# Optimization experiments

Measured on AMD Instinct MI355X. Metric: run time of the kernel, lower is better.

Reference implementation:

```python
"""Hybrid bidirectional encoder layer with sandwich RMSNorm, applied with one shared set of weights to two request batches.

Per layer:
  h = RMSNorm(x)
  proj = h @ w_in -> [q_A | k_A | v_A | q_B | k_B | v_B | gate_A | gate_B]
  mixer A: dense bidirectional GQA, per-head RMS-normalised q/k, 2-D axial rotary (row = t // GRID_W, col = t % GRID_W), swept in 128-query blocks
  mixer B: windowed bidirectional GQA (|q - k| <= 128) with learned per-head sink logit, banded 128-query blocks, 1-D rotary (theta 10000, full head dim)
  merged = sigmoid(gate_A) * (o_A @ w_branch_a) + sigmoid(gate_B) * (o_B @ w_branch_b); mix = merged @ w_out
  x = x + RMSNorm(mix)
  h = RMSNorm(x); ffn = (gelu(a) * b) @ w_down with [a | b] = centred depthwise conv3(h @ w_up)
  x = x + RMSNorm(ffn)

Inputs: x_prompt (BATCH, SEQ, D_MODEL), x_sample (DEC_BATCH, DEC_SEQ, D_MODEL), weights with leading DEPTH axis.
Outputs: (y_prompt (BATCH, SEQ, D_MODEL), y_sample (DEC_BATCH, DEC_SEQ, D_MODEL)).
"""
import jax
import jax.numpy as jnp
from jax import lax

D_MODEL = 2048
BATCH = 4
SEQ = 8192
DEPTH = 1
DEC_BATCH = 8
DEC_SEQ = 2048

HEAD_DIM = 128
N_HEADS_A = D_MODEL // 256
N_KV_A = max(1, N_HEADS_A // 4)
GROUP_A = N_HEADS_A // N_KV_A
N_HEADS_B = D_MODEL // 256
N_KV_B = max(1, N_HEADS_B // 4)
GROUP_B = N_HEADS_B // N_KV_B
Q_WIDTH_A = N_HEADS_A * HEAD_DIM
KV_WIDTH_A = N_KV_A * HEAD_DIM
Q_WIDTH_B = N_HEADS_B * HEAD_DIM
KV_WIDTH_B = N_KV_B * HEAD_DIM
IN_COLS = Q_WIDTH_A + 2 * KV_WIDTH_A + Q_WIDTH_B + 2 * KV_WIDTH_B + 2 * D_MODEL
D_FF = ((8 * D_MODEL // 3 + 255) // 256) * 256
CONV_WIDTH = 3
BLOCK_Q = 128
WINDOW = 128
GRID_W = 64
ROPE_THETA = 10000.0
EPS = 1e-6


def rms_norm(x, gain):
    xf = x.astype(jnp.float32)
    xf = xf * lax.rsqrt(jnp.mean(xf * xf, axis=-1, keepdims=True) + EPS)
    return (xf * gain.astype(jnp.float32)).astype(x.dtype)


def rope_cos_sin(pos, dim):
    inv_freq = ROPE_THETA ** (-jnp.arange(0, dim, 2, dtype=jnp.float32) / dim)
    ang = pos.astype(jnp.float32)[:, None] * inv_freq[None, :]
    ang = jnp.concatenate([ang, ang], axis=-1)
    return jnp.cos(ang), jnp.sin(ang)


def apply_rope(x, cos, sin):
    half = x.shape[-1] // 2
    xf = x.astype(jnp.float32)
    rot = jnp.concatenate([-xf[..., half:], xf[..., :half]], axis=-1)
    return (xf * cos[None, :, None, :] + rot * sin[None, :, None, :]).astype(x.dtype)


def apply_axial_rope(x, cos_r, sin_r, cos_c, sin_c):
    h = HEAD_DIM // 2
    return jnp.concatenate([apply_rope(x[..., :h], cos_r, sin_r),
                            apply_rope(x[..., h:], cos_c, sin_c)], axis=-1)


def dense_attention(q, k, v):
    B, S, Hkv, G, Dh = q.shape
    nb = S // BLOCK_Q
    qb = q.reshape(B, nb, BLOCK_Q, Hkv, G, Dh).transpose(1, 0, 2, 3, 4, 5)
    scale = Dh ** -0.5

    def one_block(qi):
        s = jnp.einsum('bqhgd,bkhd->bhgqk', qi, k, preferred_element_type=jnp.float32) * scale
        p = jax.nn.softmax(s, axis=-1)
        return jnp.einsum('bhgqk,bkhd->bqhgd', p.astype(v.dtype), v)

    o = lax.map(one_block, qb)
    return o.transpose(1, 0, 2, 3, 4, 5).reshape(B, S, Hkv * G * Dh)


def windowed_attention(q, k, v, sink):
    B, S, Hkv, G, Dh = q.shape
    nb = S // BLOCK_Q
    span = BLOCK_Q + 2 * WINDOW
    kp = jnp.pad(k, ((0, 0), (WINDOW, WINDOW), (0, 0), (0, 0)))
    vp = jnp.pad(v, ((0, 0), (WINDOW, WINDOW), (0, 0), (0, 0)))
    a = jnp.arange(BLOCK_Q)[:, None]
    b = jnp.arange(span)[None, :]
    band = (b >= a) & (b <= a + 2 * WINDOW)
    qb = q.reshape(B, nb, BLOCK_Q, Hkv, G, Dh).transpose(1, 0, 2, 3, 4, 5)
    sink_l = sink.astype(jnp.float32).reshape(Hkv, G)[None, :, :, None, None]
    scale = Dh ** -0.5

    def one_block(args):
        i, qi = args
        start = i * BLOCK_Q
        ki = lax.dynamic_slice_in_dim(kp, start, span, axis=1)
        vi = lax.dynamic_slice_in_dim(vp, start, span, axis=1)
        key_pos = start - WINDOW + jnp.arange(span)
        valid = band & ((key_pos >= 0) & (key_pos < S))[None, :]
        s = jnp.einsum('bqhgd,bkhd->bhgqk', qi, ki, preferred_element_type=jnp.float32) * scale
        s = jnp.where(valid, s, -jnp.inf)
        m = jnp.maximum(jnp.max(s, axis=-1, keepdims=True), sink_l)
        p = jnp.exp(s - m)
        p = p / (jnp.sum(p, axis=-1, keepdims=True) + jnp.exp(sink_l - m))
        return jnp.einsum('bhgqk,bkhd->bqhgd', p.astype(vi.dtype), vi)

    o = lax.map(one_block, (jnp.arange(nb), qb))
    return o.transpose(1, 0, 2, 3, 4, 5).reshape(B, S, Hkv * G * Dh)


def token_mixer(h, w_in, q_norm_a, k_norm_a, sink_b, w_branch_a, w_branch_b, w_out):
    B, S, _ = h.shape
    rows = S // GRID_W
    t = jnp.arange(S, dtype=jnp.int32)
    row_pos = jnp.repeat(jnp.arange(rows, dtype=jnp.int32), GRID_W)
    col_pos = jnp.tile(jnp.arange(GRID_W, dtype=jnp.int32), rows)
    cos_r, sin_r = rope_cos_sin(row_pos, HEAD_DIM // 2)
    cos_c, sin_c = rope_cos_sin(col_pos, HEAD_DIM // 2)
    cos_t, sin_t = rope_cos_sin(t, HEAD_DIM)

    proj = h @ w_in
    sizes = (Q_WIDTH_A, KV_WIDTH_A, KV_WIDTH_A, Q_WIDTH_B, KV_WIDTH_B, KV_WIDTH_B, D_MODEL, D_MODEL)
    offsets = [sum(sizes[:i]) for i in range(1, len(sizes))]
    qa, ka, va, qb, kb, vb, gate_a, gate_b = jnp.split(proj, offsets, axis=-1)

    qa = rms_norm(qa.reshape(B, S, N_HEADS_A, HEAD_DIM), q_norm_a)
    ka = rms_norm(ka.reshape(B, S, N_KV_A, HEAD_DIM), k_norm_a)
    qa = apply_axial_rope(qa, cos_r, sin_r, cos_c, sin_c)
    ka = apply_axial_rope(ka, cos_r, sin_r, cos_c, sin_c)
    va = va.reshape(B, S, N_KV_A, HEAD_DIM)
    o_a = dense_attention(qa.reshape(B, S, N_KV_A, GROUP_A, HEAD_DIM), ka, va)

    qb = apply_rope(qb.reshape(B, S, N_HEADS_B, HEAD_DIM), cos_t, sin_t)
    kb = apply_rope(kb.reshape(B, S, N_KV_B, HEAD_DIM), cos_t, sin_t)
    vb = vb.reshape(B, S, N_KV_B, HEAD_DIM)
    o_b = windowed_attention(qb.reshape(B, S, N_KV_B, GROUP_B, HEAD_DIM), kb, vb, sink_b)

    merged = jax.nn.sigmoid(gate_a) * (o_a @ w_branch_a) + jax.nn.sigmoid(gate_b) * (o_b @ w_branch_b)
    return merged @ w_out


def channel_mixer(h, w_up, conv_w, conv_b, w_down):
    S = h.shape[1]
    up = h @ w_up
    pad = CONV_WIDTH // 2
    up_p = jnp.pad(up, ((0, 0), (pad, pad), (0, 0)))
    conv = conv_b
    for j in range(CONV_WIDTH):
        conv = conv + up_p[:, j:j + S] * conv_w[j]
    a, b = jnp.split(conv, 2, axis=-1)
    return (jax.nn.gelu(a, approximate=True) * b) @ w_down


def run_trunk(x, norm_pre_mix, w_in, q_norm_a, k_norm_a, sink_b, w_branch_a, w_branch_b, w_out,
              norm_post_mix, norm_pre_ffn, w_up, conv_w, conv_b, w_down, norm_post_ffn):
    for l in range(DEPTH):
        h = rms_norm(x, norm_pre_mix[l])
        mix = token_mixer(h, w_in[l], q_norm_a[l], k_norm_a[l], sink_b[l],
                          w_branch_a[l], w_branch_b[l], w_out[l])
        x = x + rms_norm(mix, norm_post_mix[l])
        h = rms_norm(x, norm_pre_ffn[l])
        ffn = channel_mixer(h, w_up[l], conv_w[l], conv_b[l], w_down[l])
        x = x + rms_norm(ffn, norm_post_ffn[l])
    return x


def setup_inputs(seed: int = 0) -> dict:
    key = jax.random.key(seed)
    ks = jax.random.split(key, 17)
    f32 = jnp.float32

    def dense(k, shape, fan_in):
        return jax.random.normal(k, shape, f32) * fan_in ** -0.5

    def gain(k, n):
        return 1.0 + 0.05 * jax.random.normal(k, (DEPTH, n), f32)

    return {
        'x_prompt': jax.random.normal(ks[0], (BATCH, SEQ, D_MODEL), f32),
        'x_sample': jax.random.normal(ks[1], (DEC_BATCH, DEC_SEQ, D_MODEL), f32),
        'norm_pre_mix': gain(ks[2], D_MODEL),
        'w_in': dense(ks[3], (DEPTH, D_MODEL, IN_COLS), D_MODEL),
        'q_norm_a': gain(ks[4], HEAD_DIM),
        'k_norm_a': gain(ks[5], HEAD_DIM),
        'sink_b': 0.5 * jax.random.normal(ks[6], (DEPTH, N_HEADS_B), f32),
        'w_branch_a': dense(ks[7], (DEPTH, Q_WIDTH_A, D_MODEL), Q_WIDTH_A),
        'w_branch_b': dense(ks[8], (DEPTH, Q_WIDTH_B, D_MODEL), Q_WIDTH_B),
        'w_out': dense(ks[9], (DEPTH, D_MODEL, D_MODEL), D_MODEL),
        'norm_post_mix': gain(ks[10], D_MODEL),
        'norm_pre_ffn': gain(ks[11], D_MODEL),
        'w_up': dense(ks[12], (DEPTH, D_MODEL, 2 * D_FF), D_MODEL),
        'conv_w': dense(ks[13], (DEPTH, CONV_WIDTH, 2 * D_FF), CONV_WIDTH),
        'conv_b': 0.02 * jax.random.normal(ks[14], (DEPTH, 2 * D_FF), f32),
        'w_down': dense(ks[15], (DEPTH, D_FF, D_MODEL), D_FF),
        'norm_post_ffn': gain(ks[16], D_MODEL),
    }


def reference(x_prompt, x_sample, norm_pre_mix, w_in, q_norm_a, k_norm_a, sink_b, w_branch_a,
              w_branch_b, w_out, norm_post_mix, norm_pre_ffn, w_up, conv_w, conv_b, w_down,
              norm_post_ffn):
    y_prompt = run_trunk(x_prompt, norm_pre_mix, w_in, q_norm_a, k_norm_a, sink_b, w_branch_a,
                         w_branch_b, w_out, norm_post_mix, norm_pre_ffn, w_up, conv_w, conv_b,
                         w_down, norm_post_ffn)
    y_sample = run_trunk(x_sample, norm_pre_mix, w_in, q_norm_a, k_norm_a, sink_b, w_branch_a,
                         w_branch_b, w_out, norm_post_mix, norm_pre_ffn, w_up, conv_w, conv_b,
                         w_down, norm_post_ffn)
    return (y_prompt, y_sample)
```

## Files before the change

kernel.hip:

```cpp
#define SD_DENSE 1
#define SD_WIN 1
#define P4_ALIGN true
#define WGM_P4 6
#include <hip/hip_runtime.h>
#include <hip/hip_cooperative_groups.h>
#include <hip/hip_bf16.h>
#include <cstdio>
#include <cstdint>
#include <cmath>
namespace cg = cooperative_groups;

constexpr int NTOK = 49152, NPROMPT = 32768, DM = 2048, NIN = 7168, DFF = 5632, NUP = 11264;
constexpr int MT_UP = 194, NPAD = 254 * (MT_UP - 1) + 256 + 2;
constexpr size_t WS_TOKMAP = 131072;
constexpr float RMS_EPS = 1e-6f;
constexpr size_t MiB = 1u << 20;
constexpr size_t WS_COST = 1 * MiB, WS_SINT = 3 * MiB, WS_AX = 5 * MiB;
constexpr size_t WS_WIN = 6 * MiB, WS_WA = 34 * MiB, WS_WB = 38 * MiB, WS_WOUT = 42 * MiB, WS_WUP = 50 * MiB, WS_WDOWN = 94 * MiB;
constexpr size_t WS_SSQ = 116 * MiB;
constexpr size_t WS_H = 124 * MiB;
constexpr size_t WS_OA = 124 * MiB, WS_OB = 220 * MiB;
constexpr size_t WS_QA = 320 * MiB, WS_KA = 416 * MiB, WS_VA = 440 * MiB, WS_QB = 464 * MiB, WS_KB = 560 * MiB, WS_VB = 584 * MiB, WS_GA = 608 * MiB, WS_GB = 800 * MiB;
constexpr size_t WS_MIX = 512 * MiB;
constexpr size_t WS_X1A = 848 * MiB, WS_X1B = 6 * MiB; constexpr int X1_SPLIT = 45056;
// ... 341 lines not shown
        for (int a = 0; a < 2; ++a)
#pragma unroll
            for (int b = 0; b < 2; ++b)
#pragma unroll
                for (int m = 0; m < 4; ++m)
#pragma unroll
                    for (int n = 0; n < 2; ++n) acc[a][b][m][n] = (f32x4){0.f, 0.f, 0.f, 0.f};
        }
        cur = nxt; cA = nA; cB = nB; ++ui;
        if constexpr (ALIGN_EPI) { if (wr == 1) PG8_BAR; }
    }
    PG8_WAIT_V(0);
    if constexpr (!ALIGN_EPI) { if (wr == 0) PG8_BAR; }
    PG8_BAR;
    if constexpr (Epi::AFTER_DRAIN) { E.fused(acc, cur, wr, wc, fr, fq, lds, wid, lane); S.done(cur); }
#undef PG8_SA
#undef PG8_SB
#undef PG8_STAGE
#undef PG8_LDA
#undef PG8_LDB
#undef PG8_MMA
#undef PG8_WAIT_V
#undef PG8_WAIT_L
#undef PG8_BAR
#undef PG8_SCHED
}
}
namespace att {
using bf16 = __hip_bfloat16;
constexpr int D = 128, NW = 8, QBLK = 32, KVBLK = 64;
constexpr float SCALE = 0.088388347648318440f;
constexpr float THR = 8.f;
constexpr int LDQ = 1024, LDK = 256, LDO = 1024;
constexpr size_t SHM_V = KVBLK * D * 2, SHM_K = KVBLK * D * 2, SHM_ATTN = 2 * SHM_V + 2 * SHM_K + NW * 64 * 4;
using bf16x8 = __attribute__((ext_vector_type(8))) short;
using s16x4  = __attribute__((ext_vector_type(4))) short;
using f32x16 = __attribute__((ext_vector_type(16))) float;
using u32x4  = __attribute__((ext_vector_type(4))) unsigned;
#define KSWZ(row, colB) ((row) * 256 + ((colB) ^ (((row) & 7) << 4)))
#define SBAR() __builtin_amdgcn_sched_barrier(0)
__device__ __forceinline__ int crow(int r, int hi) { return (r & 3) + 8 * (r >> 2) + 4 * hi; }
__device__ __forceinline__ unsigned cvtpk(float lo, float hi) { unsigned r; asm volatile("v_cvt_pk_bf16_f32 %0, %1, %2" : "=v"(r) : "v"(lo), "v"(hi)); return r; }
template <bool WIN>
__device__ __forceinline__ void partialSM(f32x16& p0, f32x16& p1, float& m_reg, float& mn, float& alpha, int mb) {
  constexpr float C = SCALE * 1.4426950408889634f;
  if (WIN) {
#pragma unroll
    for (int r = 0; r < 16; ++r) { const int d0 = mb + (r & 3) + 8 * (r >> 2);
      if ((unsigned)(d0 + 128) > 256u) p0[r] = -1e30f;
      if ((unsigned)(d0 + 160) > 256u) p1[r] = -1e30f; }
  }
  float pmax = p0[0]; for (int r = 1; r < 16; ++r) pmax = fmaxf(pmax, p0[r]); for (int r = 0; r < 16; ++r) pmax = fmaxf(pmax, p1[r]);
  { auto rr = __builtin_amdgcn_permlane32_swap(__float_as_uint(pmax), __float_as_uint(pmax), false, false);
    pmax = fmaxf(__uint_as_float(rr[0]), __uint_as_float(rr[1])); }
  if (__builtin_expect(__all(pmax - m_reg <= THR / SCALE), 1)) { mn = m_reg; alpha = 1.f; }
  else { mn = fmaxf(m_reg, pmax); alpha = __builtin_amdgcn_exp2f((m_reg - mn) * C); m_reg = mn; }
  float mnC = -mn * C;
  for (int r = 0; r < 16; ++r) p0[r] = fmaf(p0[r], C, mnC); for (int r = 0; r < 16; ++r) p1[r] = fmaf(p1[r], C, mnC);
  for (int r = 0; r < 16; ++r) p0[r] = __builtin_amdgcn_exp2f(p0[r]);
}
__device__ __forceinline__ void finishSM(f32x16& p0, f32x16& p1, float alpha, float& l_reg, bf16x8& pa0, bf16x8& pa1, bf16x8& pa2, bf16x8& pa3) {
  for (int r = 0; r < 16; ++r) p1[r] = __builtin_amdgcn_exp2f(p1[r]);
  float ps = 0; for (int r = 0; r < 16; ++r) ps += p0[r]; for (int r = 0; r < 16; ++r) ps += p1[r];
  { auto rr = __builtin_amdgcn_permlane32_swap(__float_as_uint(ps), __float_as_uint(ps), false, false);
    ps = __uint_as_float(rr[0]) + __uint_as_float(rr[1]); }
  l_reg = l_reg * alpha + ps;
#define PK4(P, BASE, OUT) do { unsigned a0 = cvtpk(P[BASE + 0], P[BASE + 1]), a1 = cvtpk(P[BASE + 2], P[BASE + 3]);   \
// ... 5 lines not shown
}
__device__ __forceinline__ void qkt(f32x16& p0, f32x16& p1, const bf16* Ks, const bf16x8* qr, int r32, int hi) {
  p0 = f32x16{}; p1 = f32x16{};
  for (int d0 = 0; d0 < 8; ++d0) { int cb = (d0 * 16 + hi * 8) * 2;
    bf16x8 b0 = *reinterpret_cast<const bf16x8*>((const char*)Ks + KSWZ(r32, cb));
    bf16x8 b1 = *reinterpret_cast<const bf16x8*>((const char*)Ks + KSWZ(32 + r32, cb));
    p0 = __builtin_amdgcn_mfma_f32_32x32x16_bf16(b0, qr[d0], p0, 0, 0, 0);
    p1 = __builtin_amdgcn_mfma_f32_32x32x16_bf16(b1, qr[d0], p1, 0, 0, 0); }
}
__device__ __forceinline__ int v_st(int k, int c) { const int kk = (k & ~0xC) | ((k & 4) << 1) | ((k & 8) >> 1); return ((kk >> 3) * 4 + (c >> 5)) * 512 + ((kk & 7) * 32 + (c & 31)) * 2; }
__device__ __forceinline__ int v_rd_base(int lane) { return ((lane & 3) << 3) | (((lane >> 2) & 3) << 6) | (((lane >> 4) & 1) << 5) | (((lane >> 5) & 1) << 8); }
constexpr int v_rd_off(int d0, int ks, int half) { return d0 * 512 + ks * 4096 + half * 2048; }
template <int OFF> __device__ __forceinline__ s16x4 tr_read(int vb) {
  s16x4 r; asm volatile("ds_read_b64_tr_b16 %0, %1 offset:%2" : "=&v"(r) : "v"(vb), "i"(OFF) : "memory"); return r;
}
template <int D0> __device__ __forceinline__ void pv_one(f32x16& od, int vb, bf16x8 pa0, bf16x8 pa1, bf16x8 pa2, bf16x8 pa3) {
  const s16x4 l0 = tr_read<v_rd_off(D0, 0, 0)>(vb), h0 = tr_read<v_rd_off(D0, 0, 1)>(vb), l1 = tr_read<v_rd_off(D0, 1, 0)>(vb), h1 = tr_read<v_rd_off(D0, 1, 1)>(vb);
  const s16x4 l2 = tr_read<v_rd_off(D0, 2, 0)>(vb), h2 = tr_read<v_rd_off(D0, 2, 1)>(vb), l3 = tr_read<v_rd_off(D0, 3, 0)>(vb), h3 = tr_read<v_rd_off(D0, 3, 1)>(vb);
  asm volatile("s_waitcnt lgkmcnt(0)" ::: "memory"); SBAR();
#define PK(L, H) (bf16x8){L[0], L[1], L[2], L[3], H[0], H[1], H[2], H[3]}
  od = __builtin_amdgcn_mfma_f32_32x32x16_bf16(pa0, PK(l0, h0), od, 0, 0, 0);
  od = __builtin_amdgcn_mfma_f32_32x32x16_bf16(pa1, PK(l1, h1), od, 0, 0, 0);
  od = __builtin_amdgcn_mfma_f32_32x32x16_bf16(pa2, PK(l2, h2), od, 0, 0, 0);
  od = __builtin_amdgcn_mfma_f32_32x32x16_bf16(pa3, PK(l3, h3), od, 0, 0, 0);
#undef PK
}
__device__ __forceinline__ void pv_d0(f32x16* o, int vb, bf16x8 pa0, bf16x8 pa1, bf16x8 pa2, bf16x8 pa3) {
  pv_one<0>(o[0], vb, pa0, pa1, pa2, pa3); pv_one<1>(o[1], vb, pa0, pa1, pa2, pa3); pv_one<2>(o[2], vb, pa0, pa1, pa2, pa3); pv_one<3>(o[3], vb, pa0, pa1, pa2, pa3);
}
template <bool WIN, int SDEPTH>
__device__ __forceinline__ void attn_unit(const bf16* __restrict__ Qb, const bf16* __restrict__ Kh, const bf16* __restrict__ Vh, bf16* __restrict__ Ob, int NT, char* lds, int dk0, float sink) {
  int tid_ = threadIdx.x; asm volatile("" : "+v"(tid_));
  const int tid = tid_, wid = tid >> 6, lane = tid & 63, r32 = lane & 31, hi = lane >> 5;
  bf16* V_lds = (bf16*)lds; bf16* K_lds = (bf16*)(lds + 2 * SHM_V);
  float* ws = (float*)(lds + 2 * SHM_V + 2 * SHM_K) + wid * 64; float* li_l = ws; float* al_l = ws + 32;
  float m_reg = WIN ? sink * (1.0f / SCALE) : -1e30f, l_reg = WIN ? 1.f : 0.f; f32x16 o[4] = {}; bf16x8 qr[8];
  const int mb0 = dk0 + 4 * hi - (wid * QBLK + r32);
  const bf16* Qw = Qb + (long)(wid * QBLK + r32) * LDQ + hi * 8;
#pragma unroll
  for (int d0 = 0; d0 < 8; ++d0) qr[d0] = *reinterpret_cast<const bf16x8*>(Qw + d0 * 16);
  const int sr = tid >> 4, sc = (tid & 15) * 8, vst0 = v_st(sr, sc), vst1 = v_st(32 + sr, sc);
  const int vb0 = (int)(uintptr_t)V_lds + v_rd_base(lane);
  struct { bf16x8 vs0, vs1, ks0, ks1; } sr_[SDEPTH];
#define SLOAD(i, k0) do { sr_[i].vs0 = *reinterpret_cast<const bf16x8*>(&Vh[(long)((k0) + sr) * LDK + sc]); sr_[i].vs1 = *reinterpret_cast<const bf16x8*>(&Vh[(long)((k0) + 32 + sr) * LDK + sc]); \
    sr_[i].ks0 = *reinterpret_cast<const bf16x8*>(&Kh[(long)((k0) + sr) * LDK + sc]); sr_[i].ks1 = *reinterpret_cast<const bf16x8*>(&Kh[(long)((k0) + 32 + sr) * LDK + sc]); } while (0)
#define SWRITE(b, i) do { *(bf16x8*)((char*)V_lds + (b) * SHM_V + vst0) = sr_[i].vs0;          \
    *(bf16x8*)((char*)V_lds + (b) * SHM_V + vst1) = sr_[i].vs1; int kc = sc * 2;               \
    *(bf16x8*)((char*)K_lds + (b) * SHM_K + KSWZ(sr, kc)) = sr_[i].ks0;                       \
    *(bf16x8*)((char*)K_lds + (b) * SHM_K + KSWZ(32 + sr, kc)) = sr_[i].ks1; } while (0)
#define SWAIT() do { if constexpr (SDEPTH == 2) asm volatile("s_waitcnt vmcnt(4)" ::: "memory"); else asm volatile("s_waitcnt vmcnt(0)" ::: "memory"); } while (0)
#define RESC(a) do { if (__any((a) < 1.f)) { if (hi == 0) al_l[r32] = (a); asm volatile("s_waitcnt lgkmcnt(0)" ::: "memory"); \
    for (int d = 0; d < 4; ++d) for (int r = 0; r < 16; ++r) o[d][r] *= al_l[crow(r, hi)]; } } while (0)
  f32x16 pA0, pA1, pB0, pB1; float mnA, mnB, alA, alB; bf16x8 pa0, pa1, pa2, pa3;
  const int wq = __builtin_amdgcn_readfirstlane(wid) * QBLK;
#define NEED(j) (!WIN || ((64 * (j) + dk0 + 63 >= wq - 128) && (64 * (j) + dk0 <= wq + QBLK - 1 + 128)))
#define QKT(P0, P1, Ks, j) do { if (NEED(j)) qkt(P0, P1, Ks, qr, r32, hi); else { _Pragma("unroll") for (int r_ = 0; r_ < 16; ++r_) { P0[r_] = -1e30f; P1[r_] = -1e30f; } } } while (0)
#define PV(vb, j) do { if (NEED(j)) pv_d0(o, vb, pa0, pa1, pa2, pa3); } while (0)
  constexpr int SE = 0, SO = SDEPTH - 1;
  SLOAD(SE, 0); asm volatile("s_waitcnt vmcnt(0)" ::: "memory"); SWRITE(0, SE); __syncthreads();
  QKT(pA0, pA1, K_lds, 0); partialSM<WIN>(pA0, pA1, m_reg, mnA, alA, mb0);
  SLOAD(SO, KVBLK); if constexpr (SDEPTH == 2) { if (2 < NT) SLOAD(SE, 2 * KVBLK); }
  SWAIT(); SWRITE(1, SO); __syncthreads();
  for (int j = 1; j + 1 < NT; j += 2) {
    SBAR(); QKT(pB0, pB1, (bf16*)((char*)K_lds + SHM_K), j);
    finishSM(pA0, pA1, alA, l_reg, pa0, pa1, pa2, pa3); SBAR();
    SLOAD(SO, (j + SDEPTH) * KVBLK); SBAR();
    PV(vb0, j - 1);
    __syncthreads(); SWAIT(); SWRITE(0, SE);
    partialSM<WIN>(pB0, pB1, m_reg, mnB, alB, mb0 + 64 * j);
    RESC(alB); __syncthreads();
    SBAR(); QKT(pA0, pA1, K_lds, j + 1);
    finishSM(pB0, pB1, alB, l_reg, pa0, pa1, pa2, pa3); SBAR();
    if (SDEPTH == 1 || j + 3 < NT) SLOAD(SE, (j + 1 + SDEPTH) * KVBLK); SBAR();
    PV(vb0 + (int)SHM_V, j);
    __syncthreads(); SWAIT(); SWRITE(1, SO);
    partialSM<WIN>(pA0, pA1, m_reg, mnA, alA, mb0 + 64 * (j + 1));
    RESC(alA); __syncthreads();
  }
  SBAR(); QKT(pB0, pB1, (bf16*)((char*)K_lds + SHM_K), NT - 1);
  finishSM(pA0, pA1, alA, l_reg, pa0, pa1, pa2, pa3); SBAR();
  PV(vb0, NT - 2); partialSM<WIN>(pB0, pB1, m_reg, mnB, alB, mb0 + 64 * (NT - 1));
  __syncthreads(); RESC(alB);
  finishSM(pB0, pB1, alB, l_reg, pa0, pa1, pa2, pa3); SBAR();
  PV(vb0 + (int)SHM_V, NT - 1);
  if (hi == 0) li_l[r32] = l_reg; asm volatile("s_waitcnt lgkmcnt(0)" ::: "memory");
  float rli[16];
#pragma unroll
  for (int r = 0; r < 16; ++r) rli[r] = __builtin_amdgcn_rcpf(li_l[crow(r, hi)]);
  bf16* Ow = Ob + (long)(wid * QBLK) * LDO;
#pragma unroll
  for (int r = 0; r < 16; ++r) { int orow = crow(r, hi);
    for (int d0 = 0; d0 < 4; ++d0) Ow[(long)orow * LDO + d0 * 32 + r32] = __float2bfloat16(o[d0][r] * rli[r]); }
  asm volatile("s_waitcnt lgkmcnt(0)" ::: "memory");
#undef NEED
#undef QKT
#undef PV
#undef SLOAD
#undef SWRITE
#undef SWAIT
#undef RESC
}
#undef KSWZ
#undef SBAR
}

#ifndef SD_DENSE
#define SD_DENSE 2
#endif
#ifndef SD_WIN
#define SD_WIN 1
#endif
#ifndef WGM_P1
#define WGM_P1 4
#endif
#ifndef WGM_P3
#define WGM_P3 4
#endif
#ifndef WGM_P3C
#define WGM_P3C 4
#endif
#ifndef WGM_P4
#define WGM_P4 4
#endif
#ifndef WGM_P5
#define WGM_P5 4
#endif
// ... 109 lines not shown
    __syncthreads();
}

struct Args { const float* in[17]; float* out; unsigned char* ws; double invf_t[64]; double invf_ax[32]; };

__global__ void __launch_bounds__(NWAVES * 64, 2) mega_fwd(Args args) {
    extern __shared__ __attribute__((aligned(16))) unsigned char lds[];
    cg::grid_group grid = cg::this_grid();
    const int tid = threadIdx.x, lane = tid & 63, wave = __builtin_amdgcn_readfirstlane(tid >> 6);
    const int G = gridDim.x, bx = blockIdx.x;
    const int vcu = (G % 8 == 0) ? (bx % 8) * (G / 8) + bx / 8 : bx;
    const int gw = vcu * NWAVES + wave, NGW = G * NWAVES;
    unsigned char* ws = args.ws;
    const float* x_prompt = args.in[0]; const float* x_sample = args.in[1];
    const float* norm_pre_mix = args.in[2]; const float* w_in = args.in[3]; const float* q_norm_a = args.in[4]; const float* k_norm_a = args.in[5];
    const float* sink_b = args.in[6]; const float* w_branch_a = args.in[7]; const float* w_branch_b = args.in[8]; const float* w_out = args.in[9];
    const float* norm_post_mix = args.in[10]; const float* norm_pre_ffn = args.in[11]; const float* w_up = args.in[12]; const float* conv_w = args.in[13];
    const float* conv_b = args.in[14]; const float* w_down = args.in[15]; const float* norm_post_ffn = args.in[16];
    float* out = args.out;
    bf16r* WinT = (bf16r*)(ws + WS_WIN); bf16r* WaT = (bf16r*)(ws + WS_WA); bf16r* WbT = (bf16r*)(ws + WS_WB); bf16r* WoutT = (bf16r*)(ws + WS_WOUT);
    bf16r* WupT = (bf16r*)(ws + WS_WUP); bf16r* WdownT = (bf16r*)(ws + WS_WDOWN);
    bf16r* Hb = (bf16r*)(ws + WS_H);

    unsigned* barw = (unsigned*)(ws + 65536);
    volatile LAS unsigned* bar_st = (volatile LAS unsigned*)((LAS unsigned char*)lds + 143360);
    if (bx == 0) for (int i = tid; i < XCD_BAR_WORDS; i += NWAVES * 64) barw[i] = 0u;
    if (tid < 2) bar_st[tid] = 0u;
    XcdBarrier xbar;
#define GRID_BAR() xcd_barrier(xbar)
#ifndef SKIP_0
    for (int rep_ = 0; rep_ < (REP_PHASE == 0 ? 2 : 1); ++rep_) {
        LAS float* scr = (LAS float*)((LAS unsigned char*)lds + wave * 16384);
        constexpr int I_IN = (DM / 64) * (NIN / 32), I_A = (1024 / 64) * (DM / 32), I_OUT = (DM / 64) * (DM / 32), I_UP = (DM / 64) * (NUP / 32), I_DN = (DFF / 64) * (DM / 32);
        constexpr int NITEMS = I_IN + 2 * I_A + I_OUT + I_UP;
        for (int it = gw; it < NITEMS; it += NGW) {
            int r = it;
            if (r < I_IN) { transpose_item<1>(w_in, DM, NIN, WinT, scr, r, lane); continue; } r -= I_IN;
            if (r < I_A) { transpose_item<0>(w_branch_a, 1024, DM, WaT, scr, r, lane); continue; } r -= I_A;
            if (r < I_A) { transpose_item<0>(w_branch_b, 1024, DM, WbT, scr, r, lane); continue; } r -= I_A;
            if (r < I_OUT) { transpose_item<0>(w_out, DM, DM, WoutT, scr, r, lane); continue; } r -= I_OUT;
            transpose_item<2>(w_up, DM, NUP, WupT, scr, r, lane);
        }
        float* cost = (float*)(ws + WS_COST); float* sint = (float*)(ws + WS_SINT); float* ax = (float*)(ws + WS_AX);
        for (int e = vcu * 512 + tid; e < 8192 * 64; e += G * 512) { const int t = e >> 6, i = e & 63; double a = (double)t * args.invf_t[i]; a -= floor(a); const float fr = (float)a;
            cost[e] = __builtin_amdgcn_cosf(fr); sint[e] = __builtin_amdgcn_sinf(fr); }
        for (int e = vcu * 512 + tid; e < 128 * 32 + 64 * 32; e += G * 512) {
            const bool isrow = e < 128 * 32; const int e2 = isrow ? e : e - 128 * 32; const int pos = e2 >> 5, i = e2 & 31;
            double a = (double)pos * args.invf_ax[i]; a -= floor(a); const float fr = (float)a;
            const float c = __builtin_amdgcn_cosf(fr), s = __builtin_amdgcn_sinf(fr);
            if (isrow) { ax[e2] = c; ax[4096 + e2] = s; } else { ax[8192 + e2] = c; ax[10240 + e2] = s; } }
        for (int e = vcu * 512 + tid; e < NPAD; e += G * 512) ((int*)(ws + WS_TOKMAP))[e] = pg8::conv_row_token(e);
        for (int m0 = gw; m0 < NTOK; m0 += ROWS_P0 * NGW) {
            v4f v[ROWS_P0][8];
#pragma unroll
            for (int r = 0; r < ROWS_P0; ++r) { const int m = m0 + r * NGW; if (m < NTOK) { const v4f* xr = (const v4f*)xrow_ptr(x_prompt, x_sample, m) + lane;
#pragma unroll
                for (int j = 0; j < 8; ++j) v[r][j] = __builtin_nontemporal_load(xr + 64 * j); } }
#pragma unroll
            for (int r = 0; r < ROWS_P0; ++r) { const int m = m0 + r * NGW; if (m >= NTOK) continue;
                float s = 0.f;
#pragma unroll
                for (int j = 0; j < 8; ++j) s += (v[r][j].x * v[r][j].x + v[r][j].y * v[r][j].y) + (v[r][j].z * v[r][j].z + v[r][j].w * v[r][j].w);
                const float rstd = 1.f / sqrtf(wave_sum(s) * (1.f / DM) + RMS_EPS);
                unsigned long long* o8 = (unsigned long long*)(Hb + (size_t)m * DM) + lane;
#pragma unroll
                for (int j = 0; j < 8; ++j) { const v4f g = *((const v4f*)norm_pre_mix + lane + 64 * j);
                    o8[64 * j] = (unsigned long long)pk2(v[r][j].x * rstd * g.x, v[r][j].y * rstd * g.y) | ((unsigned long long)pk2(v[r][j].z * rstd * g.z, v[r][j].w * rstd * g.w) << 32); } }
        }
    }
#endif
    grid.sync();
    xbar = xcd_barrier_post(barw, bar_st);

#ifdef EXTRA_SYNCS
// ... 23 lines not shown
        for (int i = 0; i < 6; ++i) {
            const int u = vcu * 6 + i; const int tb = u >> 3, h = u & 7; const int t0 = tb * 256; int sbase, SL;
            if (t0 < NPROMPT) { sbase = t0 & ~8191; SL = 8192; } else { sbase = NPROMPT + ((t0 - NPROMPT) & ~2047); SL = 2048; }
            const int q0 = t0 - sbase; const int kt0 = q0 >= 128 ? q0 - 128 : 0; const int kt1 = (q0 + 384 <= SL) ? q0 + 384 : SL; const int NT = (kt1 - kt0) >> 6;
            const size_t kr = (size_t)sbase + kt0, tok0 = (size_t)t0;
            att::attn_unit<true, SD_WIN>(qB + tok0 * 1024 + h * 128, kB + kr * 256 + (h >> 2) * 128, vB + kr * 256 + (h >> 2) * 128, oB + tok0 * 1024 + h * 128, NT, (char*)lds, kt0 - q0, sink_b[h]); }
#endif
        __syncthreads();
    }
#endif
    GRID_BAR();

#ifndef SKIP_4
    for (int rep_ = 0; rep_ < (REP_PHASE == 4 ? 2 : 1); ++rep_) {
        pg8::PairOrder S; S.base.init(NTOK, DM, G, bx, WGM_P3);
        pg8::Gemm g{(const bf16r*)(ws + WS_OA), WaT, NTOK, DM, 1024, (const bf16r*)(ws + WS_OB), WbT};
        pg8::EpiGate2 E{(const bf16r*)(ws + WS_GA), (const bf16r*)(ws + WS_GB), (bf16r*)(ws + WS_MERGED)};
        pg8::gemm_phase<pg8::EpiGate2, pg8::PairOrder, true, true, false, true>((LAS unsigned char*)lds, g, S, E);
    }
#endif
    GRID_BAR();

#ifndef SKIP_5
    for (int rep_ = 0; rep_ < (REP_PHASE == 5 ? 2 : 1); ++rep_) {
        pg8::Gemm g{(const bf16r*)(ws + WS_MERGED), WoutT, NTOK, DM, DM, nullptr, nullptr}; pg8::StaticOrder S; S.init(NTOK, DM, G, bx, WGM_P3C);
        pg8::EpiBf16Plain E{(bf16r*)(ws + WS_MIX)};
        pg8::gemm_phase<pg8::EpiBf16Plain, pg8::StaticOrder, true, true, false>((LAS unsigned char*)lds, g, S, E);
    }
#endif
    GRID_BAR();

#ifndef SKIP_6
    {
        for (int P0 = gw; P0 < NPAD; P0 += 2 * NGW) {
            v4f mv[2][8], xv[2][8]; int tokr[2]; bool istok[2];
#pragma unroll
            for (int r = 0; r < 2; ++r) { const int P = P0 + r * NGW; istok[r] = false; tokr[r] = 0;
                if (P < NPAD) { const int tk = ((const int*)(ws + WS_TOKMAP))[P];
                    if (tk >= 0) { istok[r] = true; tokr[r] = tk;
                        const v2u* mrow = (const v2u*)((const bf16r*)(ws + WS_MIX) + (size_t)tokr[r] * DM) + lane; const v4f* xr = (const v4f*)xrow_ptr(x_prompt, x_sample, tokr[r]) + lane;
#pragma unroll
                        for (int j = 0; j < 8; ++j) { const v2u w = __builtin_nontemporal_load(mrow + 64 * j); mv[r][j] = (v4f){pg8::bf_lo(w.x), pg8::bf_hi(w.x), pg8::bf_lo(w.y), pg8::bf_hi(w.y)}; xv[r][j] = __builtin_nontemporal_load(xr + 64 * j); } } } }
#pragma unroll
            for (int r = 0; r < 2; ++r) { const int P = P0 + r * NGW; if (P >= NPAD) continue;
                unsigned long long* o8 = (unsigned long long*)(Hb + (size_t)P * DM) + lane;
                if (!istok[r]) {
#pragma unroll
                    for (int j = 0; j < 8; ++j) o8[64 * j] = 0ull;
                    continue; }
                unsigned long long* x1row = (unsigned long long*)(tokr[r] < X1_SPLIT ? ws + WS_X1A + (size_t)tokr[r] * (DM * 2) : ws + WS_X1B + (size_t)(tokr[r] - X1_SPLIT) * (DM * 2)) + lane;
                float s = 0.f;
#pragma unroll
                for (int j = 0; j < 8; ++j) s += (mv[r][j].x * mv[r][j].x + mv[r][j].y * mv[r][j].y) + (mv[r][j].z * mv[r][j].z + mv[r][j].w * mv[r][j].w);
                const float rstd = 1.f / sqrtf(wave_sum(s) * (1.f / DM) + RMS_EPS);
                float s2 = 0.f;
#pragma unroll
                for (int j = 0; j < 8; ++j) { const v4f g = *((const v4f*)norm_post_mix + lane + 64 * j); const v4f x1 = xv[r][j] + mv[r][j] * rstd * g; mv[r][j] = x1; __builtin_nontemporal_store((unsigned long long)pk2(x1.x, x1.y) | ((unsigned long long)pk2(x1.z, x1.w) << 32), x1row + 64 * j);
                    s2 += (x1.x * x1.x + x1.y * x1.y) + (x1.z * x1.z + x1.w * x1.w); }
                const float rstd2 = 1.f / sqrtf(wave_sum(s2) * (1.f / DM) + RMS_EPS);
#pragma unroll
                for (int j = 0; j < 8; ++j) { const v4f g = *((const v4f*)norm_pre_ffn + lane + 64 * j); const v4f x1 = mv[r][j];
                    o8[64 * j] = (unsigned long long)pk2(x1.x * rstd2 * g.x, x1.y * rstd2 * g.y) | ((unsigned long long)pk2(x1.z * rstd2 * g.z, x1.w * rstd2 * g.w) << 32); } }
        }
    }
#endif
    GRID_BAR();

#ifndef SKIP_7
    for (int rep_ = 0; rep_ < (REP_PHASE == 7 ? 2 : 1); ++rep_) {
        pg8::Gemm g{Hb, WupT, MT_UP * 256, NUP, DM, nullptr, nullptr}; pg8::StaticOrder S; S.init(MT_UP * 256, NUP, G, bx, WGM_P4);
        pg8::EpiConv E{conv_w, conv_b, (bf16r*)(ws + WS_ACT), (const int*)(ws + WS_TOKMAP)};
        pg8::gemm_phase<pg8::EpiConv, pg8::StaticOrder, P4_ALIGN, true, true>((LAS unsigned char*)lds, g, S, E);
        { constexpr int NU4 = MT_UP * (NUP / 256), I_DN4 = (DFF / 64) * (DM / 32);
          const int first_idle = NU4 % G, nidle = G - first_idle;
          int ln_ = lane, wv_ = wave; asm volatile("" : "+v"(ln_), "+s"(wv_));
          if (bx >= first_idle) { LAS float* scr = (LAS float*)((LAS unsigned char*)lds + wv_ * 16384);
              const float* wdn = *(const float* const*)((const char*)__builtin_amdgcn_kernarg_segment_ptr() + 15 * sizeof(void*));
              for (int it = (bx - first_idle) * NWAVES + wv_; it < I_DN4; it += nidle * NWAVES) transpose_item<0>(wdn, DFF, DM, (bf16r*)(ws + WS_WDOWN), scr, it, ln_); } }
    }
#endif
    GRID_BAR();

#ifndef SKIP_8
    for (int rep_ = 0; rep_ < (REP_PHASE == 8 ? 2 : 1); ++rep_) {
        pg8::Gemm g{(const bf16r*)(ws + WS_ACT), WdownT, NTOK, DM, DFF, nullptr, nullptr}; pg8::StaticOrder S; S.init(NTOK, DM, G, bx, WGM_P5);
        pg8::EpiBf16Plain E{Hb};
        pg8::gemm_phase<pg8::EpiBf16Plain, pg8::StaticOrder, true, true, false>((LAS unsigned char*)lds, g, S, E);
    }
#endif
    GRID_BAR();

#ifndef SKIP_9
    {
        for (int m0 = gw; m0 < NTOK; m0 += ROWS_P6 * NGW) {
            v4u fw[ROWS_P6][4]; v4u xw[ROWS_P6][4];
#pragma unroll
            for (int r = 0; r < ROWS_P6; ++r) { const int m = m0 + r * NGW; if (m < NTOK) { const v4u* fr_ = (const v4u*)(Hb + (size_t)m * DM) + lane; const v4u* xr_ = (const v4u*)(m < X1_SPLIT ? ws + WS_X1A + (size_t)m * (DM * 2) : ws + WS_X1B + (size_t)(m - X1_SPLIT) * (DM * 2)) + lane;
#pragma unroll
                for (int c = 0; c < 4; ++c) { fw[r][c] = __builtin_nontemporal_load(fr_ + 64 * c); xw[r][c] = __builtin_nontemporal_load(xr_ + 64 * c); } } }
#pragma unroll
            for (int r = 0; r < ROWS_P6; ++r) { const int m = m0 + r * NGW; if (m >= NTOK) continue;
                float f[4][8]; float s = 0.f;
#pragma unroll
                for (int c = 0; c < 4; ++c) { const v4u w = fw[r][c];
                    f[c][0] = pg8::bf_lo(w.x); f[c][1] = pg8::bf_hi(w.x); f[c][2] = pg8::bf_lo(w.y); f[c][3] = pg8::bf_hi(w.y); f[c][4] = pg8::bf_lo(w.z); f[c][5] = pg8::bf_hi(w.z); f[c][6] = pg8::bf_lo(w.w); f[c][7] = pg8::bf_hi(w.w);
#pragma unroll
                    for (int e = 0; e < 8; ++e) s += f[c][e] * f[c][e]; }
                const float rstd = 1.f / sqrtf(wave_sum(s) * (1.f / DM) + RMS_EPS);
                float* orow = out + (size_t)m * DM;
#pragma unroll
                for (int c = 0; c < 4; ++c) { const int e0 = 8 * lane + 512 * c;
                    const v4f g0 = *(const v4f*)(norm_post_ffn + e0), g1 = *(const v4f*)(norm_post_ffn + e0 + 4);
                    const v4u xq = xw[r][c]; v4f a0 = {pg8::bf_lo(xq.x), pg8::bf_hi(xq.x), pg8::bf_lo(xq.y), pg8::bf_hi(xq.y)}, a1 = {pg8::bf_lo(xq.z), pg8::bf_hi(xq.z), pg8::bf_lo(xq.w), pg8::bf_hi(xq.w)};
                    a0.x += f[c][0] * rstd * g0.x; a0.y += f[c][1] * rstd * g0.y; a0.z += f[c][2] * rstd * g0.z; a0.w += f[c][3] * rstd * g0.w;
                    a1.x += f[c][4] * rstd * g1.x; a1.y += f[c][5] * rstd * g1.y; a1.z += f[c][6] * rstd * g1.z; a1.w += f[c][7] * rstd * g1.w;
                    __builtin_nontemporal_store(a0, (v4f*)(orow + e0)); __builtin_nontemporal_store(a1, (v4f*)(orow + e0 + 4)); } }
        }
    }
#endif
}

extern "C" void kernel_launch(void* const* d_in, const int* in_sizes, int n_in, void* d_out, int out_size, void* d_ws, size_t ws_size, hipStream_t stream) {
    static int grid = 0;
    if (grid == 0) {
        if (n_in != 17 || ws_size < WS_END || out_size != NTOK * DM || in_sizes[0] != NPROMPT * DM) { fprintf(stderr, "kernel_launch: bad shapes n_in %d ws %zu out %d\n", n_in, ws_size, out_size); grid = -1; return; }
        int dev = 0, cus = 0, per_cu = 0;
        hipGetDevice(&dev);
        hipDeviceGetAttribute(&cus, hipDeviceAttributeMultiprocessorCount, dev);
        if (hipFuncSetAttribute((const void*)mega_fwd, hipFuncAttributeMaxDynamicSharedMemorySize, LDS_BYTES) != hipSuccess) { fprintf(stderr, "kernel_launch: hipFuncSetAttribute failed\n"); grid = -1; return; }
        if (hipOccupancyMaxActiveBlocksPerMultiprocessor(&per_cu, (const void*)mega_fwd, NWAVES * 64, LDS_BYTES) != hipSuccess || per_cu < 1) { fprintf(stderr, "kernel_launch: occupancy query says %d\n", per_cu); }
        (void)hipGetLastError();
        if (cus != 256) { fprintf(stderr, "kernel_launch: built for 256 CUs, found %d\n", cus); grid = -1; return; }
        grid = cus;
    }
    if (grid < 0) return;
    Args a{};
    for (int i = 0; i < 17; ++i) a.in[i] = (const float*)d_in[i];
    a.out = (float*)d_out; a.ws = (unsigned char*)d_ws;
    const double two_pi = 6.283185307179586476925286766559;
    for (int i = 0; i < 64; ++i) a.invf_t[i] = pow(10000.0, -(double)i / 64.0) / two_pi;
    for (int i = 0; i < 32; ++i) a.invf_ax[i] = pow(10000.0, -(double)i / 32.0) / two_pi;
    void* kargs[] = {&a};
    hipError_t e = hipLaunchCooperativeKernel((const void*)mega_fwd, dim3(grid), dim3(NWAVES * 64), kargs, LDS_BYTES, stream);
    if (e != hipSuccess) fprintf(stderr, "kernel_launch: cooperative launch failed: %s (grid %d)\n", hipGetErrorString(e), grid);
// ... 2 lines not shown
```

Baseline: 7.098 ms.

## Triple-buffer V in dense attention to drop a barrier per KV step

Adds a third LDS buffer for V tiles and, for the dense non-windowed path, unrolls the KV loop by six with rotating V/K buffer indices. This removes one __syncthreads per step because the next tile can be written while the previous V is still being read. It also moves partialSM earlier in both loops, folds the w_down transpose into the prologue transpose phase instead of running it on idle blocks after the up-projection GEMM, and pins lane in a register for the norm phases. The extra LDS per block may lower occupancy, and the prologue transpose now takes longer.

```diff
diff --git a/kernel.hip b/kernel.hip
--- a/kernel.hip
+++ b/kernel.hip
@@ -397,7 +397,7 @@
 constexpr float SCALE = 0.088388347648318440f;
 constexpr float THR = 8.f;
 constexpr int LDQ = 1024, LDK = 256, LDO = 1024;
-constexpr size_t SHM_V = KVBLK * D * 2, SHM_K = KVBLK * D * 2, SHM_ATTN = 2 * SHM_V + 2 * SHM_K + NW * 64 * 4;
+constexpr size_t SHM_V = KVBLK * D * 2, SHM_K = KVBLK * D * 2, SHM_ATTN = 3 * SHM_V + 2 * SHM_K + NW * 64 * 4;
 using bf16x8 = __attribute__((ext_vector_type(8))) short;
 using s16x4  = __attribute__((ext_vector_type(4))) short;
 using f32x16 = __attribute__((ext_vector_type(16))) float;
@@ -469,8 +469,8 @@
 __device__ __forceinline__ void attn_unit(const bf16* __restrict__ Qb, const bf16* __restrict__ Kh, const bf16* __restrict__ Vh, bf16* __restrict__ Ob, int NT, char* lds, int dk0, float sink) {
   int tid_ = threadIdx.x; asm volatile("" : "+v"(tid_));
   const int tid = tid_, wid = tid >> 6, lane = tid & 63, r32 = lane & 31, hi = lane >> 5;
-  bf16* V_lds = (bf16*)lds; bf16* K_lds = (bf16*)(lds + 2 * SHM_V);
-  float* ws = (float*)(lds + 2 * SHM_V + 2 * SHM_K) + wid * 64; float* li_l = ws; float* al_l = ws + 32;
+  bf16* V_lds = (bf16*)lds; bf16* K_lds = (bf16*)(lds + 3 * SHM_V);
+  float* ws = (float*)(lds + 3 * SHM_V + 2 * SHM_K) + wid * 64; float* li_l = ws; float* al_l = ws + 32;
   float m_reg = WIN ? sink * (1.0f / SCALE) : -1e30f, l_reg = WIN ? 1.f : 0.f; f32x16 o[4] = {}; bf16x8 qr[8];
   const int mb0 = dk0 + 4 * hi - (wid * QBLK + r32);
   const bf16* Qw = Qb + (long)(wid * QBLK + r32) * LDQ + hi * 8;
@@ -481,10 +481,11 @@
   struct { bf16x8 vs0, vs1, ks0, ks1; } sr_[SDEPTH];
 #define SLOAD(i, k0) do { sr_[i].vs0 = *reinterpret_cast<const bf16x8*>(&Vh[(long)((k0) + sr) * LDK + sc]); sr_[i].vs1 = *reinterpret_cast<const bf16x8*>(&Vh[(long)((k0) + 32 + sr) * LDK + sc]); \
     sr_[i].ks0 = *reinterpret_cast<const bf16x8*>(&Kh[(long)((k0) + sr) * LDK + sc]); sr_[i].ks1 = *reinterpret_cast<const bf16x8*>(&Kh[(long)((k0) + 32 + sr) * LDK + sc]); } while (0)
-#define SWRITE(b, i) do { *(bf16x8*)((char*)V_lds + (b) * SHM_V + vst0) = sr_[i].vs0;          \
-    *(bf16x8*)((char*)V_lds + (b) * SHM_V + vst1) = sr_[i].vs1; int kc = sc * 2;               \
+#define SWRITE2(b, i, vs) do { *(bf16x8*)((char*)V_lds + (vs) * SHM_V + vst0) = sr_[i].vs0;          \
+    *(bf16x8*)((char*)V_lds + (vs) * SHM_V + vst1) = sr_[i].vs1; int kc = sc * 2;               \
     *(bf16x8*)((char*)K_lds + (b) * SHM_K + KSWZ(sr, kc)) = sr_[i].ks0;                       \
     *(bf16x8*)((char*)K_lds + (b) * SHM_K + KSWZ(32 + sr, kc)) = sr_[i].ks1; } while (0)
+#define SWRITE(b, i) SWRITE2(b, i, b)
 #define SWAIT() do { if constexpr (SDEPTH == 2) asm volatile("s_waitcnt vmcnt(4)" ::: "memory"); else asm volatile("s_waitcnt vmcnt(0)" ::: "memory"); } while (0)
 #define RESC(a) do { if (__any((a) < 1.f)) { if (hi == 0) al_l[r32] = (a); asm volatile("s_waitcnt lgkmcnt(0)" ::: "memory"); \
     for (int d = 0; d < 4; ++d) for (int r = 0; r < 16; ++r) o[d][r] *= al_l[crow(r, hi)]; } } while (0)
@@ -498,20 +499,41 @@
   QKT(pA0, pA1, K_lds, 0); partialSM<WIN>(pA0, pA1, m_reg, mnA, alA, mb0);
   SLOAD(SO, KVBLK); if constexpr (SDEPTH == 2) { if (2 < NT) SLOAD(SE, 2 * KVBLK); }
   SWAIT(); SWRITE(1, SO); __syncthreads();
+#define HSTEP(PN0, PN1, MNN, ALN, PO0, PO1, ALO, KB, VRD, VWR, t) do { \
+    SBAR(); QKT(PN0, PN1, (bf16*)((char*)K_lds + (KB) * SHM_K), t); \
+    finishSM(PO0, PO1, ALO, l_reg, pa0, pa1, pa2, pa3); SBAR(); \
+    SLOAD(SE, ((t) + 1) * KVBLK); SBAR(); \
+    PV(vb0 + (VRD) * (int)SHM_V, (t) - 1); partialSM<WIN>(PN0, PN1, m_reg, MNN, ALN, mb0 + 64 * (t)); \
+    SWAIT(); SWRITE2((KB) ^ 1, SE, VWR); \
+    RESC(ALN); __syncthreads(); } while (0)
+  if constexpr (!WIN && SDEPTH == 1) {
+    for (int j = 1; j + 1 < NT; j += 6) {
+      HSTEP(pB0, pB1, mnB, alB, pA0, pA1, alA, 1, 0, 2, j);
+      HSTEP(pA0, pA1, mnA, alA, pB0, pB1, alB, 0, 1, 0, j + 1);
+      HSTEP(pB0, pB1, mnB, alB, pA0, pA1, alA, 1, 2, 1, j + 2);
+      HSTEP(pA0, pA1, mnA, alA, pB0, pB1, alB, 0, 0, 2, j + 3);
+      HSTEP(pB0, pB1, mnB, alB, pA0, pA1, alA, 1, 1, 0, j + 4);
+      HSTEP(pA0, pA1, mnA, alA, pB0, pB1, alB, 0, 2, 1, j + 5);
+    }
+    SBAR(); QKT(pB0, pB1, (bf16*)((char*)K_lds + SHM_K), NT - 1);
+    finishSM(pA0, pA1, alA, l_reg, pa0, pa1, pa2, pa3); SBAR();
+    PV(vb0, NT - 2); partialSM<WIN>(pB0, pB1, m_reg, mnB, alB, mb0 + 64 * (NT - 1));
+    RESC(alB);
+    finishSM(pB0, pB1, alB, l_reg, pa0, pa1, pa2, pa3); SBAR();
+    PV(vb0 + (int)SHM_V, NT - 1);
+  } else {
   for (int j = 1; j + 1 < NT; j += 2) {
     SBAR(); QKT(pB0, pB1, (bf16*)((char*)K_lds + SHM_K), j);
     finishSM(pA0, pA1, alA, l_reg, pa0, pa1, pa2, pa3); SBAR();
     SLOAD(SO, (j + SDEPTH) * KVBLK); SBAR();
-    PV(vb0, j - 1);
+    PV(vb0, j - 1); partialSM<WIN>(pB0, pB1, m_reg, mnB, alB, mb0 + 64 * j);
     __syncthreads(); SWAIT(); SWRITE(0, SE);
-    partialSM<WIN>(pB0, pB1, m_reg, mnB, alB, mb0 + 64 * j);
     RESC(alB); __syncthreads();
     SBAR(); QKT(pA0, pA1, K_lds, j + 1);
     finishSM(pB0, pB1, alB, l_reg, pa0, pa1, pa2, pa3); SBAR();
     if (SDEPTH == 1 || j + 3 < NT) SLOAD(SE, (j + 1 + SDEPTH) * KVBLK); SBAR();
-    PV(vb0 + (int)SHM_V, j);
+    PV(vb0 + (int)SHM_V, j); partialSM<WIN>(pA0, pA1, m_reg, mnA, alA, mb0 + 64 * (j + 1));
     __syncthreads(); SWAIT(); SWRITE(1, SO);
-    partialSM<WIN>(pA0, pA1, m_reg, mnA, alA, mb0 + 64 * (j + 1));
     RESC(alA); __syncthreads();
   }
   SBAR(); QKT(pB0, pB1, (bf16*)((char*)K_lds + SHM_K), NT - 1);
@@ -520,6 +542,7 @@
   __syncthreads(); RESC(alB);
   finishSM(pB0, pB1, alB, l_reg, pa0, pa1, pa2, pa3); SBAR();
   PV(vb0 + (int)SHM_V, NT - 1);
+  }
   if (hi == 0) li_l[r32] = l_reg; asm volatile("s_waitcnt lgkmcnt(0)" ::: "memory");
   float rli[16];
 #pragma unroll
@@ -528,7 +551,9 @@
 #pragma unroll
   for (int r = 0; r < 16; ++r) { int orow = crow(r, hi);
     for (int d0 = 0; d0 < 4; ++d0) Ow[(long)orow * LDO + d0 * 32 + r32] = __float2bfloat16(o[d0][r] * rli[r]); }
-  asm volatile("s_waitcnt lgkmcnt(0)" ::: "memory");
+  asm volatile("s_waitcnt lgkmcnt(0)" ::: "memory"); __syncthreads();
+#undef HSTEP
+#undef SWRITE2
 #undef NEED
 #undef QKT
 #undef PV
@@ -704,14 +729,15 @@
     for (int rep_ = 0; rep_ < (REP_PHASE == 0 ? 2 : 1); ++rep_) {
         LAS float* scr = (LAS float*)((LAS unsigned char*)lds + wave * 16384);
         constexpr int I_IN = (DM / 64) * (NIN / 32), I_A = (1024 / 64) * (DM / 32), I_OUT = (DM / 64) * (DM / 32), I_UP = (DM / 64) * (NUP / 32), I_DN = (DFF / 64) * (DM / 32);
-        constexpr int NITEMS = I_IN + 2 * I_A + I_OUT + I_UP;
+        constexpr int NITEMS = I_IN + 2 * I_A + I_OUT + I_UP + I_DN;
         for (int it = gw; it < NITEMS; it += NGW) {
             int r = it;
             if (r < I_IN) { transpose_item<1>(w_in, DM, NIN, WinT, scr, r, lane); continue; } r -= I_IN;
             if (r < I_A) { transpose_item<0>(w_branch_a, 1024, DM, WaT, scr, r, lane); continue; } r -= I_A;
             if (r < I_A) { transpose_item<0>(w_branch_b, 1024, DM, WbT, scr, r, lane); continue; } r -= I_A;
             if (r < I_OUT) { transpose_item<0>(w_out, DM, DM, WoutT, scr, r, lane); continue; } r -= I_OUT;
-            transpose_item<2>(w_up, DM, NUP, WupT, scr, r, lane);
+            if (r < I_UP) { transpose_item<2>(w_up, DM, NUP, WupT, scr, r, lane); continue; } r -= I_UP;
+            transpose_item<0>(w_down, DFF, DM, WdownT, scr, r, lane);
         }
         float* cost = (float*)(ws + WS_COST); float* sint = (float*)(ws + WS_SINT); float* ax = (float*)(ws + WS_AX);
         for (int e = vcu * 512 + tid; e < 8192 * 64; e += G * 512) { const int t = e >> 6, i = e & 63; double a = (double)t * args.invf_t[i]; a -= floor(a); const float fr = (float)a;
@@ -801,34 +827,35 @@
 
 #ifndef SKIP_6
     {
+        int lnL = lane; asm volatile("" : "+v"(lnL));
         for (int P0 = gw; P0 < NPAD; P0 += 2 * NGW) {
             v4f mv[2][8], xv[2][8]; int tokr[2]; bool istok[2];
 #pragma unroll
             for (int r = 0; r < 2; ++r) { const int P = P0 + r * NGW; istok[r] = false; tokr[r] = 0;
                 if (P < NPAD) { const int tk = ((const int*)(ws + WS_TOKMAP))[P];
                     if (tk >= 0) { istok[r] = true; tokr[r] = tk;
-                        const v2u* mrow = (const v2u*)((const bf16r*)(ws + WS_MIX) + (size_t)tokr[r] * DM) + lane; const v4f* xr = (const v4f*)xrow_ptr(x_prompt, x_sample, tokr[r]) + lane;
+                        const v2u* mrow = (const v2u*)((const bf16r*)(ws + WS_MIX) + (size_t)tokr[r] * DM) + lnL; const v4f* xr = (const v4f*)xrow_ptr(x_prompt, x_sample, tokr[r]) + lnL;
 #pragma unroll
                         for (int j = 0; j < 8; ++j) { const v2u w = __builtin_nontemporal_load(mrow + 64 * j); mv[r][j] = (v4f){pg8::bf_lo(w.x), pg8::bf_hi(w.x), pg8::bf_lo(w.y), pg8::bf_hi(w.y)}; xv[r][j] = __builtin_nontemporal_load(xr + 64 * j); } } } }
 #pragma unroll
             for (int r = 0; r < 2; ++r) { const int P = P0 + r * NGW; if (P >= NPAD) continue;
-                unsigned long long* o8 = (unsigned long long*)(Hb + (size_t)P * DM) + lane;
+                unsigned long long* o8 = (unsigned long long*)(Hb + (size_t)P * DM) + lnL;
                 if (!istok[r]) {
 #pragma unroll
                     for (int j = 0; j < 8; ++j) o8[64 * j] = 0ull;
                     continue; }
-                unsigned long long* x1row = (unsigned long long*)(tokr[r] < X1_SPLIT ? ws + WS_X1A + (size_t)tokr[r] * (DM * 2) : ws + WS_X1B + (size_t)(tokr[r] - X1_SPLIT) * (DM * 2)) + lane;
+                unsigned long long* x1row = (unsigned long long*)(tokr[r] < X1_SPLIT ? ws + WS_X1A + (size_t)tokr[r] * (DM * 2) : ws + WS_X1B + (size_t)(tokr[r] - X1_SPLIT) * (DM * 2)) + lnL;
                 float s = 0.f;
 #pragma unroll
                 for (int j = 0; j < 8; ++j) s += (mv[r][j].x * mv[r][j].x + mv[r][j].y * mv[r][j].y) + (mv[r][j].z * mv[r][j].z + mv[r][j].w * mv[r][j].w);
                 const float rstd = 1.f / sqrtf(wave_sum(s) * (1.f / DM) + RMS_EPS);
                 float s2 = 0.f;
 #pragma unroll
-                for (int j = 0; j < 8; ++j) { const v4f g = *((const v4f*)norm_post_mix + lane + 64 * j); const v4f x1 = xv[r][j] + mv[r][j] * rstd * g; mv[r][j] = x1; __builtin_nontemporal_store((unsigned long long)pk2(x1.x, x1.y) | ((unsigned long long)pk2(x1.z, x1.w) << 32), x1row + 64 * j);
+                for (int j = 0; j < 8; ++j) { const v4f g = *((const v4f*)norm_post_mix + lnL + 64 * j); const v4f x1 = xv[r][j] + mv[r][j] * rstd * g; mv[r][j] = x1; __builtin_nontemporal_store((unsigned long long)pk2(x1.x, x1.y) | ((unsigned long long)pk2(x1.z, x1.w) << 32), x1row + 64 * j);
                     s2 += (x1.x * x1.x + x1.y * x1.y) + (x1.z * x1.z + x1.w * x1.w); }
                 const float rstd2 = 1.f / sqrtf(wave_sum(s2) * (1.f / DM) + RMS_EPS);
 #pragma unroll
-                for (int j = 0; j < 8; ++j) { const v4f g = *((const v4f*)norm_pre_ffn + lane + 64 * j); const v4f x1 = mv[r][j];
+                for (int j = 0; j < 8; ++j) { const v4f g = *((const v4f*)norm_pre_ffn + lnL + 64 * j); const v4f x1 = mv[r][j];
                     o8[64 * j] = (unsigned long long)pk2(x1.x * rstd2 * g.x, x1.y * rstd2 * g.y) | ((unsigned long long)pk2(x1.z * rstd2 * g.z, x1.w * rstd2 * g.w) << 32); } }
         }
     }
@@ -840,12 +867,6 @@
         pg8::Gemm g{Hb, WupT, MT_UP * 256, NUP, DM, nullptr, nullptr}; pg8::StaticOrder S; S.init(MT_UP * 256, NUP, G, bx, WGM_P4);
         pg8::EpiConv E{conv_w, conv_b, (bf16r*)(ws + WS_ACT), (const int*)(ws + WS_TOKMAP)};
         pg8::gemm_phase<pg8::EpiConv, pg8::StaticOrder, P4_ALIGN, true, true>((LAS unsigned char*)lds, g, S, E);
-        { constexpr int NU4 = MT_UP * (NUP / 256), I_DN4 = (DFF / 64) * (DM / 32);
-          const int first_idle = NU4 % G, nidle = G - first_idle;
-          int ln_ = lane, wv_ = wave; asm volatile("" : "+v"(ln_), "+s"(wv_));
-          if (bx >= first_idle) { LAS float* scr = (LAS float*)((LAS unsigned char*)lds + wv_ * 16384);
-              const float* wdn = *(const float* const*)((const char*)__builtin_amdgcn_kernarg_segment_ptr() + 15 * sizeof(void*));
-              for (int it = (bx - first_idle) * NWAVES + wv_; it < I_DN4; it += nidle * NWAVES) transpose_item<0>(wdn, DFF, DM, (bf16r*)(ws + WS_WDOWN), scr, it, ln_); } }
     }
 #endif
     GRID_BAR();
@@ -861,10 +882,11 @@
 
 #ifndef SKIP_9
     {
+        int lnL = lane; asm volatile("" : "+v"(lnL));
         for (int m0 = gw; m0 < NTOK; m0 += ROWS_P6 * NGW) {
             v4u fw[ROWS_P6][4]; v4u xw[ROWS_P6][4];
 #pragma unroll
-            for (int r = 0; r < ROWS_P6; ++r) { const int m = m0 + r * NGW; if (m < NTOK) { const v4u* fr_ = (const v4u*)(Hb + (size_t)m * DM) + lane; const v4u* xr_ = (const v4u*)(m < X1_SPLIT ? ws + WS_X1A + (size_t)m * (DM * 2) : ws + WS_X1B + (size_t)(m - X1_SPLIT) * (DM * 2)) + lane;
+            for (int r = 0; r < ROWS_P6; ++r) { const int m = m0 + r * NGW; if (m < NTOK) { const v4u* fr_ = (const v4u*)(Hb + (size_t)m * DM) + lnL; const v4u* xr_ = (const v4u*)(m < X1_SPLIT ? ws + WS_X1A + (size_t)m * (DM * 2) : ws + WS_X1B + (size_t)(m - X1_SPLIT) * (DM * 2)) + lnL;
 #pragma unroll
                 for (int c = 0; c < 4; ++c) { fw[r][c] = __builtin_nontemporal_load(fr_ + 64 * c); xw[r][c] = __builtin_nontemporal_load(xr_ + 64 * c); } } }
 #pragma unroll
@@ -878,7 +900,7 @@
                 const float rstd = 1.f / sqrtf(wave_sum(s) * (1.f / DM) + RMS_EPS);
                 float* orow = out + (size_t)m * DM;
 #pragma unroll
-                for (int c = 0; c < 4; ++c) { const int e0 = 8 * lane + 512 * c;
+                for (int c = 0; c < 4; ++c) { const int e0 = 8 * lnL + 512 * c;
                     const v4f g0 = *(const v4f*)(norm_post_ffn + e0), g1 = *(const v4f*)(norm_post_ffn + e0 + 4);
                     const v4u xq = xw[r][c]; v4f a0 = {pg8::bf_lo(xq.x), pg8::bf_hi(xq.x), pg8::bf_lo(xq.y), pg8::bf_hi(xq.y)}, a1 = {pg8::bf_lo(xq.z), pg8::bf_hi(xq.z), pg8::bf_lo(xq.w), pg8::bf_hi(xq.w)};
                     a0.x += f[c][0] * rstd * g0.x; a0.y += f[c][1] * rstd * g0.y; a0.z += f[c][2] * rstd * g0.z; a0.w += f[c][3] * rstd * g0.w;
```

Result: no change. 7.046 ms, median of 2 (-0.7%).
